# Performance work log

Hardware: AMD Instinct MI355X
Metric: run time of the kernel (lower is better)

Reference implementation:

```python
import math
import jax, jax.numpy as jnp
from jax import lax
import numpy as np

D_MODEL = 1024
BATCH = 32
SEQ = 256
DEPTH = 2
DEC_BATCH = 8
DEC_SEQ = 4096

GRID_W = 64
POS_BASE = 10000.0
N_DIR = 2
N_HEADS = 4
HEAD_DK = D_MODEL // (2 * N_HEADS)
HEAD_DV = D_MODEL // N_HEADS
DK = N_HEADS * HEAD_DK
DV = N_HEADS * HEAD_DV
GATE_RANK = 16
GATE_TAU = 16.0
CHUNK = 64
S5_WIDTH = D_MODEL // 2
S5_GROUP = 16
S5_GROUPS = S5_WIDTH // S5_GROUP
S5_STATE = 64
D_FF = 4 * D_MODEL
N_MOD = 6
EPS = 1e-6
SPLITS = (DK, DK, DV, DV, N_DIR * GATE_RANK, S5_WIDTH, D_MODEL, D_MODEL)
SPLIT_IDX = tuple(int(i) for i in np.cumsum(SPLITS)[:-1])
D_IN = int(sum(SPLITS))


def rms_norm(x, g):
    x32 = x.astype(jnp.float32)
    y = x32 * lax.rsqrt(jnp.mean(jnp.square(x32), -1, keepdims=True) + EPS) * g.astype(jnp.float32)
    return y.astype(x.dtype)


def grid_pos_embed(n_tokens, dim):
    rows = n_tokens // GRID_W
    r = jnp.repeat(jnp.arange(rows, dtype=jnp.float32), GRID_W)
    col = jnp.tile(jnp.arange(GRID_W, dtype=jnp.float32), rows)
    quarter = dim // 4
    omega = 1.0 / (POS_BASE ** (jnp.arange(quarter, dtype=jnp.float32) / quarter))
    ar = r[:, None] * omega
    ac = col[:, None] * omega
    return jnp.concatenate([jnp.sin(ar), jnp.cos(ar), jnp.sin(ac), jnp.cos(ac)], axis=-1)


def gla_scan(q, k, v, log_a, s0):
    B, T, H, _ = q.shape
    dv = v.shape[-1]
    n = T // CHUNK

    def blocks(a):
        return a.reshape(B, n, CHUNK, H, a.shape[-1]).transpose(1, 0, 3, 2, 4)

    qb, kb, vb, gb = blocks(q), blocks(k), blocks(v), blocks(log_a)
    cum = jnp.cumsum(gb, axis=3)
    total = cum[:, :, :, -1:, :]
    q_dec = qb * jnp.exp(cum)
    k_in = kb * jnp.exp(-cum)
    k_out = kb * jnp.exp(total - cum)
    mask = jnp.tril(jnp.ones((CHUNK, CHUNK), dtype=bool))
    scores = jnp.where(mask, jnp.einsum('nbhid,nbhjd->nbhij', q_dec, k_in), 0.0)
    o_intra = jnp.einsum('nbhij,nbhjv->nbhiv', scores, vb)

    def step(s, inp):
        qd, ko, vv, tot = inp
        o = jnp.einsum('bhid,bhdv->bhiv', qd, s)
        s = jnp.exp(tot[:, :, 0, :])[..., None] * s + jnp.einsum('bhjd,bhjv->bhdv', ko, vv)
        return s, o

    s_final, o_inter = lax.scan(step, s0, (q_dec, k_out, vb, total))
    o = (o_intra + o_inter).transpose(1, 0, 3, 2, 4).reshape(B, T, H, dv)
    return o, s_final


def gla_mixer(q, k, v, r, glr, w_gate_up, b_gate, norm_g, s0):
    B, T, _ = q.shape
    dtype = q.dtype
    f32 = jnp.float32
    qh = q.astype(f32).reshape(B, T, N_HEADS, HEAD_DK) * (HEAD_DK ** -0.5)
    kh = k.astype(f32).reshape(B, T, N_HEADS, HEAD_DK)
    vh = v.astype(f32).reshape(B, T, N_HEADS, HEAD_DV)
    z = jnp.einsum('btnr,nrk->btnk', glr.astype(f32).reshape(B, T, N_DIR, GATE_RANK),
                   w_gate_up.astype(f32)) + b_gate.astype(f32)
    log_a = (jax.nn.log_sigmoid(z) / GATE_TAU).reshape(B, T, N_DIR, N_HEADS, HEAD_DK)
    s0 = s0.astype(f32)
    o_f, s_f = gla_scan(qh, kh, vh, log_a[:, :, 0], s0[:, 0])
    flip = lambda a: jnp.flip(a, axis=1)
    o_b, s_b = gla_scan(flip(qh), flip(kh), flip(vh), flip(log_a[:, :, 1]), s0[:, 1])
    o = o_f + flip(o_b)
    o = o * lax.rsqrt(jnp.mean(jnp.square(o), -1, keepdims=True) + EPS) * norm_g.astype(f32)
    o = o.reshape(B, T, DV) * jax.nn.silu(r.astype(f32))
    return o.astype(dtype), jnp.stack([s_f, s_b], axis=1)


def _linear_recurrence(earlier, later):
    a_e, b_e = earlier
    a_l, b_l = later
    return a_l * a_e, a_l * b_e + b_l


def s5_direction(u, lam_re, lam_im, log_step, b_re, b_im, c_re, c_im, s0_re, s0_im):
    T = u.shape[1]
    lam = lax.complex(lam_re, lam_im)
    lam_bar = jnp.exp(lam * jnp.exp(log_step)[:, None])
    b_bar = ((lam_bar - 1.0) / lam)[..., None] * lax.complex(b_re, b_im)
    bu = jnp.einsum('btgn,gpn->tbgp', u.astype(jnp.complex64), b_bar)
    bu = bu.at[0].add(lam_bar * lax.complex(s0_re, s0_im))
    a = jnp.broadcast_to(lam_bar, (T, 1) + lam_bar.shape)
    _, s = lax.associative_scan(_linear_recurrence, (a, bu), axis=0)
    y = jnp.einsum('tbgp,gnp->btgn', s, lax.complex(c_re, c_im)).real
    return y, s[-1].real, s[-1].imag


def s5_mixer(u, s5_params, d, w_glu, b_glu, s0_re, s0_im):
    B, T, _ = u.shape
    f32 = jnp.float32
    u32 = u.astype(f32)
    ug = u32.reshape(B, T, S5_GROUPS, S5_GROUP)
    prm = [p_.astype(f32) for p_ in s5_params]
    s0_re = s0_re.astype(f32)
    s0_im = s0_im.astype(f32)
    y_f, f_re, f_im = s5_direction(ug, *[p_[0] for p_ in prm], s0_re[:, 0], s0_im[:, 0])
    y_b, b_re, b_im = s5_direction(jnp.flip(ug, 1), *[p_[1] for p_ in prm], s0_re[:, 1], s0_im[:, 1])
    y = (y_f + jnp.flip(y_b, 1)).reshape(B, T, S5_WIDTH) + d.astype(f32) * u32
    y = jax.nn.gelu(y)
    y = y * jax.nn.sigmoid(y @ w_glu.astype(f32) + b_glu.astype(f32))
    return y.astype(u.dtype), jnp.stack([f_re, b_re], axis=1), jnp.stack([f_im, b_im], axis=1)


def trunk_layer(x, mod, gla_s0, s5_s0_re, s5_s0_im, p):
    shift1, scale1, gate1, shift2, scale2, gate2 = jnp.split(mod[:, None, :], N_MOD, axis=-1)
    h = rms_norm(x, p["norm1_g"]) * (1 + scale1) + shift1
    q, k, v, r, glr, u, ga, gb = jnp.split(h @ p["w_in"], SPLIT_IDX, axis=-1)
    o_gla, gla_state = gla_mixer(q, k, v, r, glr, p["w_gate_up"], p["b_gate"], p["gla_norm_g"], gla_s0)
    o_s5, s5_re, s5_im = s5_mixer(u, p["s5"], p["s5_d"], p["w_glu"], p["b_glu"], s5_s0_re, s5_s0_im)
    merged = (jax.nn.sigmoid(ga) * (o_gla @ p["w_proj_gla"])
              + jax.nn.sigmoid(gb) * (o_s5 @ p["w_proj_s5"]))
    x = x + gate1 * (merged @ p["w_out"])
    h2 = rms_norm(x, p["norm2_g"]) * (1 + scale2) + shift2
    x = x + gate2 * (jnp.square(jax.nn.relu(h2 @ p["w_ff1"])) @ p["w_ff2"])
    return x, gla_state, s5_re, s5_im


def setup_inputs(seed: int = 0) -> dict:
    key = jax.random.key(seed)
    ks = iter(jax.random.split(key, 40))
    f32 = jnp.float32

    def nrm(shape, scale):
        return scale * jax.random.normal(next(ks), shape, f32)

    n_idx = jnp.arange(S5_STATE, dtype=f32)
    s5_shape = (DEPTH, N_DIR, S5_GROUPS, S5_STATE)
    return {
        "x_prompt": nrm((BATCH, SEQ, D_MODEL), 1.0),
        "x_sample": nrm((DEC_BATCH, DEC_SEQ, D_MODEL), 1.0),
        "c": nrm((DEC_BATCH, D_MODEL), 1.0),
        "cache_gla_state": nrm((DEC_BATCH, DEPTH, N_DIR, N_HEADS, HEAD_DK, HEAD_DV), 1.0),
        "state_s5_re": nrm((DEC_BATCH, DEPTH, N_DIR, S5_GROUPS, S5_STATE), 0.5),
        "state_s5_im": nrm((DEC_BATCH, DEPTH, N_DIR, S5_GROUPS, S5_STATE), 0.5),
        "c_ctx": nrm((D_MODEL,), 1.0),
        "w_mod": nrm((DEPTH, D_MODEL, N_MOD * D_MODEL), 0.5 * D_MODEL ** -0.5),
        "b_mod": nrm((DEPTH, N_MOD * D_MODEL), 0.02),
        "norm1_g": 1.0 + nrm((DEPTH, D_MODEL), 0.02),
        "w_in": nrm((DEPTH, D_MODEL, D_IN), D_MODEL ** -0.5),
        "w_gate_up": nrm((DEPTH, N_DIR, GATE_RANK, DK), GATE_RANK ** -0.5),
        "b_gate": nrm((DEPTH, N_DIR, DK), 0.1),
        "gla_norm_g": 1.0 + nrm((DEPTH, HEAD_DV), 0.02),
        "w_proj_gla": nrm((DEPTH, DV, D_MODEL), DV ** -0.5),
        "s5_lam_re": -0.5 + nrm(s5_shape, 0.01),
        "s5_lam_im": math.pi * n_idx + nrm(s5_shape, 0.01),
        "s5_log_step": jax.random.uniform(next(ks), (DEPTH, N_DIR, S5_GROUPS), f32,
                                          math.log(1e-3), math.log(1e-1)),
        "s5_b_re": nrm((DEPTH, N_DIR, S5_GROUPS, S5_STATE, S5_GROUP), (2 * S5_GROUP) ** -0.5),
        "s5_b_im": nrm((DEPTH, N_DIR, S5_GROUPS, S5_STATE, S5_GROUP), (2 * S5_GROUP) ** -0.5),
        "s5_c_re": nrm((DEPTH, N_DIR, S5_GROUPS, S5_GROUP, S5_STATE), S5_STATE ** -0.5),
        "s5_c_im": nrm((DEPTH, N_DIR, S5_GROUPS, S5_GROUP, S5_STATE), S5_STATE ** -0.5),
        "s5_d": nrm((DEPTH, S5_WIDTH), 0.5),
        "w_glu": nrm((DEPTH, S5_WIDTH, S5_WIDTH), S5_WIDTH ** -0.5),
        "b_glu": nrm((DEPTH, S5_WIDTH), 0.02),
        "w_proj_s5": nrm((DEPTH, S5_WIDTH, D_MODEL), S5_WIDTH ** -0.5),
        "w_out": nrm((DEPTH, D_MODEL, D_MODEL), D_MODEL ** -0.5),
        "norm2_g": 1.0 + nrm((DEPTH, D_MODEL), 0.02),
        "w_ff1": nrm((DEPTH, D_MODEL, D_FF), D_MODEL ** -0.5),
        "w_ff2": nrm((DEPTH, D_FF, D_MODEL), D_FF ** -0.5),
        "final_g": 1.0 + nrm((D_MODEL,), 0.02),
    }


def reference(x_prompt, x_sample, c, cache_gla_state, state_s5_re, state_s5_im, c_ctx,
              w_mod, b_mod, norm1_g, w_in, w_gate_up, b_gate, gla_norm_g, w_proj_gla,
              s5_lam_re, s5_lam_im, s5_log_step, s5_b_re, s5_b_im, s5_c_re, s5_c_im, s5_d,
              w_glu, b_glu, w_proj_s5, w_out, norm2_g, w_ff1, w_ff2, final_g):
    layers = [dict(norm1_g=norm1_g[l], w_in=w_in[l], w_gate_up=w_gate_up[l], b_gate=b_gate[l],
                   gla_norm_g=gla_norm_g[l], w_proj_gla=w_proj_gla[l],
                   s5=(s5_lam_re[l], s5_lam_im[l], s5_log_step[l], s5_b_re[l], s5_b_im[l],
                       s5_c_re[l], s5_c_im[l]),
                   s5_d=s5_d[l], w_glu=w_glu[l], b_glu=b_glu[l], w_proj_s5=w_proj_s5[l],
                   w_out=w_out[l], norm2_g=norm2_g[l], w_ff1=w_ff1[l], w_ff2=w_ff2[l])
              for l in range(DEPTH)]

    nb = x_prompt.shape[0]
    gla0 = jnp.zeros((nb, N_DIR, N_HEADS, HEAD_DK, HEAD_DV), jnp.float32)
    s50 = jnp.zeros((nb, N_DIR, S5_GROUPS, S5_STATE), jnp.float32)
    xc = x_prompt
    gla_list, s5_re_list, s5_im_list = [], [], []
    for l in range(DEPTH):
        mod_ctx = (jax.nn.silu(c_ctx) @ w_mod[l] + b_mod[l])[None]
        xc, g_st, s_re, s_im = trunk_layer(xc, mod_ctx, gla0, s50, s50, layers[l])
        gla_list.append(g_st)
        s5_re_list.append(s_re)
        s5_im_list.append(s_im)
    y_prompt = rms_norm(xc, final_g)
    new_gla_state = jnp.stack(gla_list, axis=1)
    new_s5_re = jnp.stack(s5_re_list, axis=1)
    new_s5_im = jnp.stack(s5_im_list, axis=1)

    xs = x_sample + grid_pos_embed(x_sample.shape[1], D_MODEL).astype(x_sample.dtype)
    for l in range(DEPTH):
        mod = jax.nn.silu(c) @ w_mod[l] + b_mod[l]
        xs, _, _, _ = trunk_layer(xs, mod, cache_gla_state[:, l], state_s5_re[:, l],
                                  state_s5_im[:, l], layers[l])
    y_sample = rms_norm(xs, final_g)

    return (y_prompt, y_sample, new_gla_state, new_s5_re, new_s5_im)
```

## Files before the change

kernel.hip:

```cpp
#include <hip/hip_runtime.h>
#include <hip/hip_cooperative_groups.h>
#include <cstdio>
namespace cg = cooperative_groups;

#ifndef MULTI_LAUNCH
#define MULTI_LAUNCH 0
#endif

#ifndef REP_MASK
#define REP_MASK 0
#endif
#ifndef PHASE_SEL
#define PHASE_SEL -1
#endif
#define EN(q) (PHASE_SEL < 0 || PHASE_SEL == (q))
#define LAS __attribute__((address_space(3)))
typedef unsigned short bf16_t;
typedef short bf16x8 __attribute__((ext_vector_type(8)));
typedef float f32x4 __attribute__((ext_vector_type(4)));
typedef unsigned u32x4 __attribute__((ext_vector_type(4)));
typedef unsigned u32x2 __attribute__((ext_vector_type(2)));

constexpr int NTHR = 512;
constexpr int TOK = 40960, TOKP = 8192;
// ... 268 lines not shown
__device__ __forceinline__ bool conv_job(const P& p, int l, int j, ConvJob& J) {
    bf16_t* W = (bf16_t*)(p.ws + WS_W);
    const float* win = p.in[lnd(10)] + (size_t)l * 1024 * 5664;
    J.scale = 1.0f;
    switch (j) {
        case 0: J = {win, 5664, 1024, 0, 512, 512, W + W_A / 2, 0.08838834764831845f}; break;
        case 1: J = {win, 5664, 1024, 512, 512, 512, W + W_A / 2 + (size_t)512 * 1024, 1.f}; break;
        case 2: J = {win, 5664, 1024, 1024, 1024, 1024, W + W_A / 2 + (size_t)1024 * 1024, 1.f}; break;
        case 3: J = {win, 5664, 1024, 3072, 32, 256, W + W_A / 2 + (size_t)2048 * 1024, 1.f}; break;
        case 4: J = {win, 5664, 1024, 3104, 512, 512, W + W_A / 2 + (size_t)2304 * 1024, 1.f}; break;
        case 5: J = {win, 5664, 1024, 2048, 1024, 1024, W + W_B / 2, 1.f}; break;
        case 6: J = {win, 5664, 1024, 3616, 1024, 1024, W + W_B / 2 + (size_t)1024 * 1024, 1.f}; break;
        case 7: J = {win, 5664, 1024, 4640, 1024, 1024, W + W_B / 2 + (size_t)2048 * 1024, 1.f}; break;
        case 8: J = {p.in[lnd(14)] + (size_t)l * 1024 * 1024, 1024, 1024, 0, 1024, 1024, W + W_PG / 2, 1.f}; break;
        case 9: J = {p.in[lnd(23)] + (size_t)l * 512 * 512, 512, 512, 0, 512, 512, W + W_GLU / 2, 1.f}; break;
        case 10: J = {p.in[lnd(25)] + (size_t)l * 512 * 1024, 1024, 512, 0, 1024, 1024, W + W_PS / 2, 1.f}; break;
        case 11: J = {p.in[lnd(26)] + (size_t)l * 1024 * 1024, 1024, 1024, 0, 1024, 1024, W + W_OUT / 2, 1.f}; break;
        case 12: J = {p.in[lnd(28)] + (size_t)l * 1024 * 4096, 4096, 1024, 0, 4096, 4096, W + W_1 / 2, 1.f}; break;
        case 13: J = {p.in[lnd(29)] + (size_t)l * 4096 * 1024, 1024, 4096, 0, 1024, 1024, W + W_2 / 2, 1.f}; break;
        default: return false;
    }
    return true;
}
constexpr int CONV_TILES = 4224;
__device__ __forceinline__ void conv_tile(const P& p, int l, int tile, LAS float* sT) {
    const int tid = tid_();
    ConvJob J; int j = 0, rem = tile;
    for (; j < 14; ++j) { conv_job(p, l, j, J); const int nt = (J.ndst / 64) * (J.K / 64); if (rem < nt) break; rem -= nt; }
    const int kts = J.K / 64, ntile = rem / kts, ktile = rem % kts, n0 = ntile * 64, k0 = ktile * 64;
    {
        const int kk = tid >> 4, c4 = (tid & 15) * 4;
#pragma unroll
        for (int i = 0; i < 2; ++i) {
            const int k = kk + 32 * i; f32x4 v = (f32x4){0.f, 0.f, 0.f, 0.f};
            if (n0 + c4 < J.nvalid) v = *(const f32x4*)(J.src + (size_t)(k0 + k) * J.ld + J.c0 + n0 + c4);
#pragma unroll
            for (int e = 0; e < 4; ++e) sT[(c4 + e) * 65 + k] = v[e] * J.scale;
        }
    }
    __syncthreads();
    {
        const int n = tid >> 3, ks = (tid & 7) * 8; u32x4 w;
        const LAS float* s = sT + n * 65 + ks;
        w.x = pk_bf16(s[0], s[1]); w.y = pk_bf16(s[2], s[3]); w.z = pk_bf16(s[4], s[5]); w.w = pk_bf16(s[6], s[7]);
        *(u32x4*)(J.dst + (size_t)(n0 + n) * J.K + k0 + ks) = w;
    }
}

__device__ __forceinline__ void mod_task(const P& p, int m, LAS float* sm) {
    const int tid = tid_(), l = m / 192, colbase = (m % 192) * 32, cl = tid & 31, ks = tid >> 5;
    LAS float* SC = sm; LAS float* RED = sm + 9216;
    for (int i = tid; i < 9216; i += NTHR) { const int j = i >> 10, k = i & 1023; const float c = (j == 0) ? p.in[lnd(6)][k] : p.in[lnd(2)][(j - 1) * 1024 + k]; SC[i] = c * sigmoidf_(c); }
    __syncthreads();
    float acc[9];
#pragma unroll
    for (int j = 0; j < 9; ++j) acc[j] = 0.f;
    const float* w = p.in[lnd(7)] + (size_t)l * 1024 * 6144 + colbase + cl;
    for (int k8 = 0; k8 < 64; k8 += 16) { float wv[16];
#pragma unroll
        for (int u = 0; u < 16; ++u) wv[u] = w[(size_t)(ks * 64 + k8 + u) * 6144];
#pragma unroll
        for (int u = 0; u < 16; ++u)
#pragma unroll
            for (int j = 0; j < 9; ++j) acc[j] += SC[j * 1024 + ks * 64 + k8 + u] * wv[u]; }
#pragma unroll
    for (int j = 0; j < 9; ++j) RED[(ks * 9 + j) * 32 + cl] = acc[j];
    __syncthreads();
    if (tid < 288) { const int j = tid >> 5, c = tid & 31; float s = 0.f;
#pragma unroll
        for (int q = 0; q < 16; ++q) s += RED[(q * 9 + j) * 32 + c];
        float* mod = (float*)(p.ws + WS_MOD);
        mod[((size_t)l * 9 + j) * 6144 + colbase + c] = s + p.in[lnd(8)][(size_t)l * 6144 + colbase + c]; }
}

__device__ __forceinline__ void s5_mats(const P& p, int l, int g, LAS float* sm) {
    const int tid = tid_();
    LAS float* KF = sm; LAS float* KB = sm + 8192; LAS float* LT = sm + 16384; LAS float* CC = sm + 20608; LAS float* BB = sm + 22656;
    bf16_t* MC = (bf16_t*)(p.ws + WS_R1) + (size_t)g * 512 * 768;
    bf16_t* EM = (bf16_t*)(p.ws + WS_EMAT) + (size_t)g * 256 * 512;
    for (int d = 0; d < 2; ++d) {
        const int pg = (l * 2 + d) * 32 + g;
        const float* lamr = p.in[lnd(15)] + (size_t)pg * 64; const float* lami = p.in[lnd(16)] + (size_t)pg * 64;
        const float dt = expf(p.in[lnd(17)][pg]);
        const float* bre = p.in[lnd(18)] + (size_t)pg * 1024; const float* bim = p.in[lnd(19)] + (size_t)pg * 1024;
        const float* cre = p.in[lnd(20)] + (size_t)pg * 1024; const float* cim = p.in[lnd(21)] + (size_t)pg * 1024;
        for (int i = tid; i < 33 * 64; i += NTHR) { const int tau = i >> 6, pp = i & 63; const float a = expf(lamr[pp] * dt * (float)tau); float s, c; sincosf(lami[pp] * dt * (float)tau, &s, &c); LT[2 * i] = a * c; LT[2 * i + 1] = a * s; }
        for (int i = tid; i < 1024; i += NTHR) { CC[2 * i] = cre[i]; CC[2 * i + 1] = cim[i]; }
        for (int i = tid; i < 1024; i += NTHR) {
            const int pp = i >> 4; const float lr = lamr[pp], li = lami[pp]; float s, c; sincosf(li * dt, &s, &c);
            const float em1 = expm1f(lr * dt); float sh, ch; sincosf(0.5f * li * dt, &sh, &ch);
            const float nr = em1 * c - 2.f * sh * sh, ni = (em1 + 1.f) * s;
            const float inv = 1.f / (lr * lr + li * li);
            const float qr = (nr * lr + ni * li) * inv, qi = (ni * lr - nr * li) * inv;
            const float br = bre[i], bi = bim[i];
            BB[2 * i] = qr * br - qi * bi; BB[2 * i + 1] = qr * bi + qi * br;
        }
        __syncthreads();
        {
            const int tau = tid >> 4, n = tid & 15; float acc[16];
#pragma unroll
            for (int m = 0; m < 16; ++m) acc[m] = 0.f;
            for (int pp = 0; pp < 64; ++pp) {
                const float cr = CC[2 * (n * 64 + pp)], ci = CC[2 * (n * 64 + pp) + 1], lr = LT[2 * (tau * 64 + pp)], li = LT[2 * (tau * 64 + pp) + 1];
                const float xr = cr * lr - ci * li, xi = cr * li + ci * lr;
#pragma unroll
                for (int m = 0; m < 16; ++m) acc[m] += xr * BB[2 * (pp * 16 + m)] - xi * BB[2 * (pp * 16 + m) + 1];
            }
            LAS float* Kd = d ? KB : KF;
#pragma unroll
            for (int m = 0; m < 16; ++m) Kd[(tau * 16 + n) * 16 + m] = acc[m];
        }
        {
            const int pp = tid >> 3, cseg = tid & 7;
#pragma unroll 1
            for (int jj = 0; jj < 4; ++jj) {
                const int j = cseg * 4 + jj, e = d == 0 ? 31 - j : j; const float lr = LT[2 * (e * 64 + pp)], li = LT[2 * (e * 64 + pp) + 1];
                float re[16], im[16];
#pragma unroll
                for (int m = 0; m < 16; ++m) { const float br = BB[2 * (pp * 16 + m)], bi = BB[2 * (pp * 16 + m) + 1]; re[m] = lr * br - li * bi; im[m] = lr * bi + li * br; }
                bf16_t* er = EM + (size_t)(d * 128 + pp) * 512 + j * 16; bf16_t* ei = EM + (size_t)(d * 128 + 64 + pp) * 512 + j * 16;
#pragma unroll
                for (int h = 0; h < 2; ++h) {
                    u32x4 w; w.x = pk_bf16(re[8 * h], re[8 * h + 1]); w.y = pk_bf16(re[8 * h + 2], re[8 * h + 3]); w.z = pk_bf16(re[8 * h + 4], re[8 * h + 5]); w.w = pk_bf16(re[8 * h + 6], re[8 * h + 7]); *(u32x4*)(er + 8 * h) = w;
                    u32x4 x; x.x = pk_bf16(im[8 * h], im[8 * h + 1]); x.y = pk_bf16(im[8 * h + 2], im[8 * h + 3]); x.z = pk_bf16(im[8 * h + 4], im[8 * h + 5]); x.w = pk_bf16(im[8 * h + 6], im[8 * h + 7]); *(u32x4*)(ei + 8 * h) = x;
                }
            }
        }
        {
            const int t = tid >> 4, n = tid & 15, f = d == 0 ? t + 1 : 32 - t;
            bf16_t* mr = MC + (size_t)tid * 768 + 512 + d * 128;
#pragma unroll 1
            for (int p8 = 0; p8 < 8; ++p8) {
                float re[8], im[8];
#pragma unroll
                for (int q = 0; q < 8; ++q) { const int pp = p8 * 8 + q; const float cr = CC[2 * (n * 64 + pp)], ci = CC[2 * (n * 64 + pp) + 1], lr = LT[2 * (f * 64 + pp)], li = LT[2 * (f * 64 + pp) + 1];
                    re[q] = cr * lr - ci * li; im[q] = -(cr * li + ci * lr); }
                u32x4 w; w.x = pk_bf16(re[0], re[1]); w.y = pk_bf16(re[2], re[3]); w.z = pk_bf16(re[4], re[5]); w.w = pk_bf16(re[6], re[7]); *(u32x4*)(mr + p8 * 8) = w;
                u32x4 x; x.x = pk_bf16(im[0], im[1]); x.y = pk_bf16(im[2], im[3]); x.z = pk_bf16(im[4], im[5]); x.w = pk_bf16(im[6], im[7]); *(u32x4*)(mr + 64 + p8 * 8) = x;
            }
        }
        __syncthreads();
    }
    {
        const int t = tid >> 4, n = tid & 15; const float dsk = p.in[lnd(22)][(size_t)l * 512 + g * 16 + n];
        bf16_t* mr = MC + (size_t)tid * 768;
#pragma unroll 1
        for (int j = 0; j < 32; ++j) {
            float v[16];
#pragma unroll
            for (int m = 0; m < 16; ++m) v[m] = 0.f;
            if (j <= t) { const LAS float* k = KF + ((t - j) * 16 + n) * 16;
#pragma unroll
                for (int m = 0; m < 16; ++m) v[m] += k[m]; }
            if (j >= t) { const LAS float* k = KB + ((j - t) * 16 + n) * 16;
#pragma unroll
                for (int m = 0; m < 16; ++m) v[m] += k[m]; }
            if (j == t) {
#pragma unroll
                for (int m = 0; m < 16; ++m) v[m] += (m == n) ? dsk : 0.f; }
            u32x4 w; w.x = pk_bf16(v[0], v[1]); w.y = pk_bf16(v[2], v[3]); w.z = pk_bf16(v[4], v[5]); w.w = pk_bf16(v[6], v[7]); *(u32x4*)(mr + j * 16) = w;
            u32x4 x; x.x = pk_bf16(v[8], v[9]); x.y = pk_bf16(v[10], v[11]); x.z = pk_bf16(v[12], v[13]); x.w = pk_bf16(v[14], v[15]); *(u32x4*)(mr + j * 16 + 8) = x;
        }
    }
}

__device__ __forceinline__ void phase_prep(const P& p, int l, LAS unsigned char* lds) {
    LAS float* sm = (LAS float*)lds;
    const int nmod = (l == 0) ? 384 : 0, total = 32 + nmod + CONV_TILES;
    for (int task = bid_(); task < total; task += gridDim.x) {
        if (task < 32) s5_mats(p, l, task, sm);
        else if (task < 32 + nmod) mod_task(p, task - 32, sm);
        else conv_tile(p, l, task - 32 - nmod, sm);
        __syncthreads();
    }
}

__device__ __forceinline__ void norm_row_write(const f32x4 (&x)[4], const float* g, const float* mod, int shoff, int scoff, bf16_t* hrow, int lane) {
    float ss = 0.f;
#pragma unroll
    for (int i = 0; i < 4; ++i) ss += x[i][0] * x[i][0] + x[i][1] * x[i][1] + x[i][2] * x[i][2] + x[i][3] * x[i][3];
    ss = wave_sum(ss);
    const float rstd = rsqrtf(ss * (1.0f / 1024.0f) + 1e-6f);
#pragma unroll
    for (int i = 0; i < 4; ++i) { const int d = i * 256 + lane * 4; const f32x4 gg = *(const f32x4*)(g + d), sc = *(const f32x4*)(mod + scoff + d), sh = *(const f32x4*)(mod + shoff + d);
        f32x4 h;
#pragma unroll
        for (int e = 0; e < 4; ++e) h[e] = x[i][e] * rstd * gg[e] * (1.f + sc[e]) + sh[e];
        store4bf(hrow + d, h); }
}
__device__ __forceinline__ void phase_norm(const P& p, int l, int which) {
    const int lane = tid_() & 63, gw = bid_() * 8 + (tid_() >> 6), nw = gridDim.x * 8;
    const float* g = (which == 1 ? p.in[lnd(9)] : p.in[lnd(27)]) + (size_t)l * 1024;
    const float* modl = (const float*)(p.ws + WS_MOD) + (size_t)l * 9 * 6144;
    const int shoff = which == 1 ? 0 : 3072, scoff = which == 1 ? 1024 : 4096;
    bf16_t* H = (bf16_t*)(p.ws + WS_R2); float* X = p.out;
    if (which == 1 && l == 0) {
        for (int item = gw; item < 4096 + 8192; item += nw) {
            if (item < 4096) {
                const int n = item; const float rr = (float)(n >> 6), cc = (float)(n & 63); f32x4 pe[4];
#pragma unroll
                for (int e = 0; e < 4; ++e) { const float om = expf(-(float)(lane * 4 + e) * (9.210340371976184f / 256.0f)); float s, c; sincosf(rr * om, &s, &c); pe[0][e] = s; pe[1][e] = c; sincosf(cc * om, &s, &c); pe[2][e] = s; pe[3][e] = c; }
                for (int b = 0; b < 8; ++b) { const int row = TOKP + b * 4096 + n; const float* src = p.in[lnd(1)] + ((size_t)b * 4096 + n) * 1024; f32x4 x[4];
#pragma unroll
                    for (int i = 0; i < 4; ++i) { x[i] = *(const f32x4*)(src + i * 256 + lane * 4) + pe[i]; *(f32x4*)(X + (size_t)row * 1024 + i * 256 + lane * 4) = x[i]; }
                    norm_row_write(x, g, modl + (size_t)(1 + b) * 6144, shoff, scoff, H + (size_t)row * 1024, lane); }
            } else { const int row = item - 4096; const float* src = p.in[lnd(0)] + (size_t)row * 1024; f32x4 x[4];
#pragma unroll
                for (int i = 0; i < 4; ++i) { x[i] = *(const f32x4*)(src + i * 256 + lane * 4); *(f32x4*)(X + (size_t)row * 1024 + i * 256 + lane * 4) = x[i]; }
                norm_row_write(x, g, modl, shoff, scoff, H + (size_t)row * 1024, lane); }
        }
    } else {
        const bf16_t* DL = (const bf16_t*)(p.ws + (which == 1 ? WS_R2 : WS_R3));
        for (int row = gw; row < TOK; row += nw) { f32x4 x[4];
#pragma unroll
            for (int i = 0; i < 4; ++i) { float* xp = X + (size_t)row * 1024 + i * 256 + lane * 4; x[i] = *(const f32x4*)xp + load4bf(DL + (size_t)row * 1024 + i * 256 + lane * 4); *(f32x4*)xp = x[i]; }
            norm_row_write(x, g, modl + (size_t)mod_index(row) * 6144, shoff, scoff, H + (size_t)row * 1024, lane); }
    }
}
__device__ __forceinline__ void phase_final(const P& p) {
    const int lane = tid_() & 63, gw = bid_() * 8 + (tid_() >> 6), nw = gridDim.x * 8; float* X = p.out; const float* g = p.in[lnd(30)]; const bf16_t* DL = (const bf16_t*)(p.ws + WS_R2);
    for (int row = gw; row < TOK; row += nw) { f32x4 x[4]; float ss = 0.f;
#pragma unroll
        for (int i = 0; i < 4; ++i) { x[i] = *(const f32x4*)(X + (size_t)row * 1024 + i * 256 + lane * 4) + load4bf(DL + (size_t)row * 1024 + i * 256 + lane * 4); ss += x[i][0] * x[i][0] + x[i][1] * x[i][1] + x[i][2] * x[i][2] + x[i][3] * x[i][3]; }
        ss = wave_sum(ss); const float rstd = rsqrtf(ss * (1.0f / 1024.0f) + 1e-6f);
#pragma unroll
        for (int i = 0; i < 4; ++i) { const f32x4 gg = *(const f32x4*)(g + i * 256 + lane * 4); *(f32x4*)(X + (size_t)row * 1024 + i * 256 + lane * 4) = x[i] * rstd * gg; } }
}

__device__ __forceinline__ void phase_s5scan(const P& p, int l) {
    const float* E = (const float*)(p.ws + WS_E); bf16_t* UG = (bf16_t*)(p.ws + WS_R5);
    float* ore = p.out + (size_t)TOK * 1024 + 16777216; float* oim = ore + 262144;
    for (int task = bid_(); task < 320; task += gridDim.x) {
        const int idx = task * NTHR + tid_(), pp = idx & 63, d = (idx >> 6) & 1, g = (idx >> 7) & 31, s = 39 - (idx >> 12);
        const int nch = s < 32 ? 8 : 128, cbase = s < 32 ? s * 8 : 256 + (s - 32) * 128;
        const int pg = (l * 2 + d) * 32 + g; const float dt = expf(p.in[lnd(17)][pg]);
        const float a = expf(p.in[lnd(15)][(size_t)pg * 64 + pp] * dt * 32.f); float sn, cs; sincosf(p.in[lnd(16)][(size_t)pg * 64 + pp] * dt * 32.f, &sn, &cs);
        const float ar = a * cs, ai = a * sn;
        float sr = 0.f, si = 0.f;
        if (s >= 32) { const size_t o = ((((size_t)(s - 32) * 2 + l) * 2 + d) * 32 + g) * 64 + pp; sr = p.in[lnd(4)][o]; si = p.in[lnd(5)][o]; }
        const float* Eb = E + ((size_t)(g * 1280 + cbase) * 256 + d * 128 + pp);
        bf16_t* Ub = UG + ((size_t)(g * 1280 + cbase) * 768 + 512 + d * 128 + pp);
        for (int c0 = 0; c0 < nch; c0 += 8) {
            float er[8], ei[8];
#pragma unroll
            for (int k = 0; k < 8; ++k) { const int c = d == 0 ? c0 + k : nch - 1 - (c0 + k); er[k] = Eb[(size_t)c * 256]; ei[k] = Eb[(size_t)c * 256 + 64]; }
#pragma unroll
            for (int k = 0; k < 8; ++k) { const int c = d == 0 ? c0 + k : nch - 1 - (c0 + k);
                Ub[(size_t)c * 768] = f2bf(sr); Ub[(size_t)c * 768 + 64] = f2bf(si);
                const float nr = ar * sr - ai * si + er[k], ni = ar * si + ai * sr + ei[k]; sr = nr; si = ni; }
// ... 39 lines not shown
            float off = 0.f, total = 0.f;
#pragma unroll
            for (int q = 0; q < 4; ++q) { const float v = sT4[q * 128 + d]; total += v; if (dir == 0 ? (q < tq) : (q > tq)) off += v; }
            bf16_t* QD = dir == 0 ? Q : QB; bf16_t* KI = dir == 0 ? Kk : KB;
#pragma unroll
            for (int i = 0; i < 16; ++i) { const float cm = cum[i] + off; const size_t o = (size_t)(tb + tq * 16 + i) * 512 + h * 128 + d;
                QD[o] = f2bf(qv[i] * __expf(cm)); KI[o] = f2bf(kv[i] * __expf(-cm)); }
            if (tq == 0) ((float*)(p.ws + (dir == 0 ? WS_TOTF : WS_TOTB)))[(size_t)c64 * 512 + h * 128 + d] = total;
            __syncthreads();
        }
    }
}

constexpr int GLA_GRP = 71168;
typedef short s16x4 __attribute__((ext_vector_type(4)));
__device__ __forceinline__ bf16x8 tr_frag(const LAS bf16_t* base, int stride, int krow0, int col0, int fr, int fq) {
    const LAS bf16_t* q = base + (krow0 + 8 * fq + (fr >> 2)) * stride + col0 + 4 * (fr & 3);
    const s16x4 a = __builtin_amdgcn_ds_read_tr16_b64_v4i16((LAS s16x4*)q);
    const s16x4 b = __builtin_amdgcn_ds_read_tr16_b64_v4i16((LAS s16x4*)(q + 4 * stride));
    return __builtin_shufflevector(a, b, 0, 1, 2, 3, 4, 5, 6, 7);
}
#define LDS_BAR() do { asm volatile("s_waitcnt lgkmcnt(0)" ::: "memory"); __builtin_amdgcn_s_barrier(); asm volatile("" ::: "memory"); } while (0)
__device__ __forceinline__ void phase_gla(const P& p, int l, LAS unsigned char* lds) {
    const int tid = tid_(), grp = tid >> 8, gt = tid & 255, wv = (tid >> 6) & 3, lane = tid & 63, fr = lane & 15, fq = lane >> 4;
    LAS unsigned char* gl = lds + grp * GLA_GRP;
    LAS bf16_t* sQ = (LAS bf16_t*)gl; LAS bf16_t* sK = (LAS bf16_t*)(gl + 17408); LAS bf16_t* sV = (LAS bf16_t*)(gl + 34816);
    LAS bf16_t* sP = (LAS bf16_t*)(gl + 44032); LAS bf16_t* sS = (LAS bf16_t*)(gl + 53248); LAS float* sTot = (LAS float*)(gl + 70656);
    const bf16_t* QD = grp == 0 ? (const bf16_t*)(p.ws + WS_R3) : (const bf16_t*)(p.ws + WS_R5);
    const bf16_t* KI = QD + (size_t)TOK * 512;
    const bf16_t* V = (const bf16_t*)(p.ws + WS_R4);
    const float* TOT = (const float*)(p.ws + (grp == 0 ? WS_TOTF : WS_TOTB));
    bf16_t* O = (bf16_t*)(p.ws + WS_R1);
    float* OST = p.out + (size_t)TOK * 1024;
    const int G = gridDim.x, b = bid_();
    const bool custom = (G == 256);
    const int ntask_mine = custom ? (b < 128 ? 1 : 4) : ((640 - b + G - 1) / G);
    for (int ti = 0; ti < ntask_mine; ++ti) {
        const int task = custom ? (b < 128 ? b : b + 128 * ti) : b + G * ti;
        if (task >= 640) break;
        const bool sample = task < 128;
        const int t2 = sample ? task : task - 128, sb = t2 >> 4, h = (t2 >> 2) & 3, vs = t2 & 3;
        const int base = sample ? TOKP + sb * 4096 : sb * 256, nch = sample ? 64 : 4;
        f32x4 accS[2][4];
#pragma unroll
        for (int dt = 0; dt < 2; ++dt)
#pragma unroll
            for (int vt = 0; vt < 4; ++vt) {
                f32x4 a = (f32x4){0.f, 0.f, 0.f, 0.f};
                if (sample) { const float* cp = p.in[lnd(3)] + (((((size_t)sb * 2 + l) * 2 + grp) * 4 + h) * 128 + 16 * (2 * wv + dt) + 4 * fq) * 256 + vs * 64 + 16 * vt + fr;
#pragma unroll
                    for (int e = 0; e < 4; ++e) a[e] = cp[(size_t)e * 256]; }
                accS[dt][vt] = a;
                u32x2 w; w.x = pk_bf16(a[0], a[1]); w.y = pk_bf16(a[2], a[3]);
                *(LAS u32x2*)(sS + (16 * vt + fr) * 136 + 16 * (2 * wv + dt) + 4 * fq) = w;
            }
        u32x4 rq[4], rk[4], rv[2]; float rt = 0.f;
#define GLA_LOAD(ci) do { const int tb_ = base + (ci) * 64; \
        _Pragma("unroll") for (int i = 0; i < 4; ++i) { const int idx = gt + 256 * i, row = idx >> 4, c16 = idx & 15; const size_t o = (size_t)(tb_ + row) * 512 + h * 128 + c16 * 8; rq[i] = *(const u32x4*)(QD + o); rk[i] = *(const u32x4*)(KI + o); } \
        _Pragma("unroll") for (int i = 0; i < 2; ++i) { const int idx = gt + 256 * i, row = idx >> 3, c8 = idx & 7; rv[i] = *(const u32x4*)(V + (size_t)(tb_ + row) * 1024 + h * 256 + vs * 64 + c8 * 8); } \
        if (gt < 128) rt = TOT[(size_t)(tb_ >> 6) * 512 + h * 128 + gt]; } while (0)
#define GLA_STORE() do { \
        _Pragma("unroll") for (int i = 0; i < 4; ++i) { const int idx = gt + 256 * i, row = idx >> 4, c16 = idx & 15; *(LAS u32x4*)(sQ + row * 136 + c16 * 8) = rq[i]; *(LAS u32x4*)(sK + row * 136 + c16 * 8) = rk[i]; } \
        _Pragma("unroll") for (int i = 0; i < 2; ++i) { const int idx = gt + 256 * i, row = idx >> 3, c8 = idx & 7; *(LAS u32x4*)(sV + row * 72 + c8 * 8) = rv[i]; } \
        if (gt < 128) sTot[gt] = rt; } while (0)
        GLA_LOAD(grp == 0 ? 0 : nch - 1);
        GLA_STORE();
        __syncthreads();
        for (int s = 0; s < nch; ++s) {
            const int ci = grp == 0 ? s : nch - 1 - s, tb = base + ci * 64;
            const bool second = (s >= (nch >> 1));
            if (s + 1 < nch) GLA_LOAD(grp == 0 ? s + 1 : nch - 2 - s);
            u32x2 oprev[4];
#pragma unroll
            for (int it = 0; it < 4; ++it) oprev[it] = (u32x2){0u, 0u};
            if (second) {
#pragma unroll
                for (int it = 0; it < 4; ++it) oprev[it] = *(const u32x2*)(O + (size_t)(tb + 16 * it + fr) * 1024 + h * 256 + vs * 64 + 16 * wv + 4 * fq);
            }
#pragma unroll
            for (int jt = 0; jt < 4; ++jt) {
                f32x4 acc = (f32x4){0.f, 0.f, 0.f, 0.f};
                const bool skip = grp == 0 ? (jt > wv) : (jt < wv);
                if (!skip) {
#pragma unroll
                    for (int ks = 0; ks < 4; ++ks) { const bf16x8 a = *(const LAS bf16x8*)(sQ + (16 * wv + fr) * 136 + 32 * ks + 8 * fq); const bf16x8 bb = *(const LAS bf16x8*)(sK + (16 * jt + fr) * 136 + 32 * ks + 8 * fq);
                        acc = __builtin_amdgcn_mfma_f32_16x16x32_bf16(a, bb, acc, 0, 0, 0); }
                }
#pragma unroll
                for (int e = 0; e < 4; ++e) { const int i = 16 * wv + 4 * fq + e, j = 16 * jt + fr; const bool keep = grp == 0 ? (j <= i) : (j >= i); sP[i * 72 + j] = f2bf(keep ? acc[e] : 0.f); }
            }
            LDS_BAR();
            bf16x8 vf[4][2];
#pragma unroll
            for (int vt = 0; vt < 4; ++vt)
#pragma unroll
                for (int ks = 0; ks < 2; ++ks) vf[vt][ks] = tr_frag(sV, 72, 32 * ks, 16 * vt, fr, fq);
#pragma unroll
            for (int it = 0; it < 4; ++it) {
                f32x4 acc = (f32x4){0.f, 0.f, 0.f, 0.f};
#pragma unroll
                for (int ks = 0; ks < 2; ++ks) { const bf16x8 pf = *(const LAS bf16x8*)(sP + (16 * it + fr) * 72 + 32 * ks + 8 * fq);
                    bf16x8 vsel = vf[0][ks];
                    if (wv == 1) vsel = vf[1][ks]; else if (wv == 2) vsel = vf[2][ks]; else if (wv == 3) vsel = vf[3][ks];
                    acc = __builtin_amdgcn_mfma_f32_16x16x32_bf16(vsel, pf, acc, 0, 0, 0); }
#pragma unroll
                for (int ks = 0; ks < 4; ++ks) { const bf16x8 qf = *(const LAS bf16x8*)(sQ + (16 * it + fr) * 136 + 32 * ks + 8 * fq); const bf16x8 sf = *(const LAS bf16x8*)(sS + (16 * wv + fr) * 136 + 32 * ks + 8 * fq);
                    acc = __builtin_amdgcn_mfma_f32_16x16x32_bf16(sf, qf, acc, 0, 0, 0); }
                if (second) acc = acc + (f32x4){bflo(oprev[it].x), bfhi(oprev[it].x), bflo(oprev[it].y), bfhi(oprev[it].y)};
                store4bf(O + (size_t)(tb + 16 * it + fr) * 1024 + h * 256 + vs * 64 + 16 * wv + 4 * fq, acc);
            }
#pragma unroll
            for (int dt = 0; dt < 2; ++dt) {
                bf16x8 kf[2];
#pragma unroll
                for (int ks = 0; ks < 2; ++ks) kf[ks] = tr_frag(sK, 136, 32 * ks, 16 * (2 * wv + dt), fr, fq);
                const f32x4 tt = *(const LAS f32x4*)(sTot + 16 * (2 * wv + dt) + 4 * fq);
                const f32x4 sc = (f32x4){__expf(tt[0]), __expf(tt[1]), __expf(tt[2]), __expf(tt[3])};
#pragma unroll
                for (int vt = 0; vt < 4; ++vt) {
#pragma unroll
                    for (int ks = 0; ks < 2; ++ks) accS[dt][vt] = __builtin_amdgcn_mfma_f32_16x16x32_bf16(kf[ks], vf[vt][ks], accS[dt][vt], 0, 0, 0);
                    accS[dt][vt] = accS[dt][vt] * sc;
                }
            }
            LDS_BAR();
#pragma unroll
            for (int dt = 0; dt < 2; ++dt)
#pragma unroll
                for (int vt = 0; vt < 4; ++vt) { u32x2 w; w.x = pk_bf16(accS[dt][vt][0], accS[dt][vt][1]); w.y = pk_bf16(accS[dt][vt][2], accS[dt][vt][3]);
                    *(LAS u32x2*)(sS + (16 * vt + fr) * 136 + 16 * (2 * wv + dt) + 4 * fq) = w; }
            if (s + 1 < nch) GLA_STORE();
            __syncthreads();
        }
        if (!sample) {
#pragma unroll
            for (int dt = 0; dt < 2; ++dt)
#pragma unroll
                for (int vt = 0; vt < 4; ++vt) { float* op = OST + (((((size_t)sb * 2 + l) * 2 + grp) * 4 + h) * 128 + 16 * (2 * wv + dt) + 4 * fq) * 256 + vs * 64 + 16 * vt + fr;
#pragma unroll
                    for (int e = 0; e < 4; ++e) op[(size_t)e * 256] = accS[dt][vt][e]; }
        }
    }
#undef GLA_LOAD
#undef GLA_STORE
}

__device__ __forceinline__ void phase_glapost(const P& p, int l) {
    const int lane = tid_() & 63, gw = bid_() * 8 + (tid_() >> 6), nw = gridDim.x * 8;
    bf16_t* O = (bf16_t*)(p.ws + WS_R1); const bf16_t* R = (const bf16_t*)(p.ws + WS_R3);
    const float* gn = p.in[lnd(13)] + (size_t)l * 256 + (lane & 15) * 16;
    for (int row = gw; row < TOK; row += nw) {
        const size_t o = (size_t)row * 1024 + lane * 16; float x[16], r[16];
#pragma unroll
        for (int hh = 0; hh < 2; ++hh) { const u32x4 a = *(const u32x4*)(O + o + 8 * hh), c = *(const u32x4*)(R + o + 8 * hh);
            x[8 * hh + 0] = bflo(a.x); x[8 * hh + 1] = bfhi(a.x); x[8 * hh + 2] = bflo(a.y); x[8 * hh + 3] = bfhi(a.y); x[8 * hh + 4] = bflo(a.z); x[8 * hh + 5] = bfhi(a.z); x[8 * hh + 6] = bflo(a.w); x[8 * hh + 7] = bfhi(a.w);
// ... 169 lines not shown
```

Measured before the change: 5.577 ms.

## Restructure GLA chunk loop, split S5 prep work, widen conv tiles, batch row loads

The GLA chunk loop is reworked so each wave computes its own output rows. Q fragments are hoisted and reused, the masked-tile skip is dropped, and the prior output is loaded before the next chunk's prefetch. The full block barrier is replaced by an LDS-only barrier except at the half-way point. The work split also changes: S5 matrix prep is divided into four parts per group for more parallel tasks, conversion tiles grow from 64 to 128 K-columns, and the residual/norm and final-norm phases batch loads for several rows before computing to add memory-level parallelism. Task indexing in GLA is permuted to spread heads across XCDs. The changes risk higher register pressure, extra MFMA work on masked tiles, and subtle synchronisation hazards.

New measurement: 5.322 ms. 4.6% less time.

```diff
diff --git a/kernel.hip b/kernel.hip
--- a/kernel.hip
+++ b/kernel.hip
@@ -314,28 +314,30 @@
     }
     return true;
 }
-constexpr int CONV_TILES = 4224;
+constexpr int CONV_TILES = 2112;
 __device__ __forceinline__ void conv_tile(const P& p, int l, int tile, LAS float* sT) {
     const int tid = tid_();
     ConvJob J; int j = 0, rem = tile;
-    for (; j < 14; ++j) { conv_job(p, l, j, J); const int nt = (J.ndst / 64) * (J.K / 64); if (rem < nt) break; rem -= nt; }
-    const int kts = J.K / 64, ntile = rem / kts, ktile = rem % kts, n0 = ntile * 64, k0 = ktile * 64;
+    for (; j < 14; ++j) { conv_job(p, l, j, J); const int nt = (J.ndst / 64) * (J.K / 128); if (rem < nt) break; rem -= nt; }
+    const int kts = J.K / 128, ntile = rem / kts, ktile = rem % kts, n0 = ntile * 64, k0 = ktile * 128;
     {
-        const int kk = tid >> 4, c4 = (tid & 15) * 4;
-#pragma unroll
-        for (int i = 0; i < 2; ++i) {
-            const int k = kk + 32 * i; f32x4 v = (f32x4){0.f, 0.f, 0.f, 0.f};
-            if (n0 + c4 < J.nvalid) v = *(const f32x4*)(J.src + (size_t)(k0 + k) * J.ld + J.c0 + n0 + c4);
-#pragma unroll
-            for (int e = 0; e < 4; ++e) sT[(c4 + e) * 65 + k] = v[e] * J.scale;
-        }
+        const int kk = tid >> 4, c4 = (tid & 15) * 4; f32x4 v[4];
+#pragma unroll
+        for (int i = 0; i < 4; ++i) { v[i] = (f32x4){0.f, 0.f, 0.f, 0.f};
+            if (n0 + c4 < J.nvalid) v[i] = *(const f32x4*)(J.src + (size_t)(k0 + kk + 32 * i) * J.ld + J.c0 + n0 + c4); }
+#pragma unroll
+        for (int i = 0; i < 4; ++i)
+#pragma unroll
+            for (int e = 0; e < 4; ++e) sT[(c4 + e) * 129 + kk + 32 * i] = v[i][e] * J.scale;
     }
     __syncthreads();
     {
-        const int n = tid >> 3, ks = (tid & 7) * 8; u32x4 w;
-        const LAS float* s = sT + n * 65 + ks;
-        w.x = pk_bf16(s[0], s[1]); w.y = pk_bf16(s[2], s[3]); w.z = pk_bf16(s[4], s[5]); w.w = pk_bf16(s[6], s[7]);
-        *(u32x4*)(J.dst + (size_t)(n0 + n) * J.K + k0 + ks) = w;
+        const int n = tid >> 3, ks = (tid & 7) * 16;
+        const LAS float* sp = sT + n * 129 + ks;
+#pragma unroll
+        for (int hh = 0; hh < 2; ++hh) { u32x4 w; const LAS float* q = sp + 8 * hh;
+            w.x = pk_bf16(q[0], q[1]); w.y = pk_bf16(q[2], q[3]); w.z = pk_bf16(q[4], q[5]); w.w = pk_bf16(q[6], q[7]);
+            *(u32x4*)(J.dst + (size_t)(n0 + n) * J.K + k0 + ks + 8 * hh) = w; }
     }
 }
 
@@ -365,8 +367,8 @@
         mod[((size_t)l * 9 + j) * 6144 + colbase + c] = s + p.in[lnd(8)][(size_t)l * 6144 + colbase + c]; }
 }
 
-__device__ __forceinline__ void s5_mats(const P& p, int l, int g, LAS float* sm) {
-    const int tid = tid_();
+__device__ __forceinline__ void s5_mats(const P& p, int l, int gq, LAS float* sm) {
+    const int tid = tid_(), g = gq >> 2, part = gq & 3;
     LAS float* KF = sm; LAS float* KB = sm + 8192; LAS float* LT = sm + 16384; LAS float* CC = sm + 20608; LAS float* BB = sm + 22656;
     bf16_t* MC = (bf16_t*)(p.ws + WS_R1) + (size_t)g * 512 * 768;
     bf16_t* EM = (bf16_t*)(p.ws + WS_EMAT) + (size_t)g * 256 * 512;
@@ -404,8 +406,7 @@
         }
         {
             const int pp = tid >> 3, cseg = tid & 7;
-#pragma unroll 1
-            for (int jj = 0; jj < 4; ++jj) {
+            { const int jj = part;
                 const int j = cseg * 4 + jj, e = d == 0 ? 31 - j : j; const float lr = LT[2 * (e * 64 + pp)], li = LT[2 * (e * 64 + pp) + 1];
                 float re[16], im[16];
 #pragma unroll
@@ -422,7 +423,7 @@
             const int t = tid >> 4, n = tid & 15, f = d == 0 ? t + 1 : 32 - t;
             bf16_t* mr = MC + (size_t)tid * 768 + 512 + d * 128;
 #pragma unroll 1
-            for (int p8 = 0; p8 < 8; ++p8) {
+            for (int p8 = 2 * part; p8 < 2 * part + 2; ++p8) {
                 float re[8], im[8];
 #pragma unroll
                 for (int q = 0; q < 8; ++q) { const int pp = p8 * 8 + q; const float cr = CC[2 * (n * 64 + pp)], ci = CC[2 * (n * 64 + pp) + 1], lr = LT[2 * (f * 64 + pp)], li = LT[2 * (f * 64 + pp) + 1];
@@ -437,7 +438,7 @@
         const int t = tid >> 4, n = tid & 15; const float dsk = p.in[lnd(22)][(size_t)l * 512 + g * 16 + n];
         bf16_t* mr = MC + (size_t)tid * 768;
 #pragma unroll 1
-        for (int j = 0; j < 32; ++j) {
+        for (int j = 8 * part; j < 8 * part + 8; ++j) {
             float v[16];
 #pragma unroll
             for (int m = 0; m < 16; ++m) v[m] = 0.f;
@@ -458,11 +459,11 @@
 
 __device__ __forceinline__ void phase_prep(const P& p, int l, LAS unsigned char* lds) {
     LAS float* sm = (LAS float*)lds;
-    const int nmod = (l == 0) ? 384 : 0, total = 32 + nmod + CONV_TILES;
+    const int nmod = (l == 0) ? 384 : 0, total = 128 + nmod + CONV_TILES;
     for (int task = bid_(); task < total; task += gridDim.x) {
-        if (task < 32) s5_mats(p, l, task, sm);
-        else if (task < 32 + nmod) mod_task(p, task - 32, sm);
-        else conv_tile(p, l, task - 32 - nmod, sm);
+        if (task < 128) s5_mats(p, l, task, sm);
+        else if (task < 128 + nmod) mod_task(p, task - 128, sm);
+        else conv_tile(p, l, task - 128 - nmod, sm);
         __syncthreads();
     }
 }
@@ -492,10 +493,16 @@
                 const int n = item; const float rr = (float)(n >> 6), cc = (float)(n & 63); f32x4 pe[4];
 #pragma unroll
                 for (int e = 0; e < 4; ++e) { const float om = expf(-(float)(lane * 4 + e) * (9.210340371976184f / 256.0f)); float s, c; sincosf(rr * om, &s, &c); pe[0][e] = s; pe[1][e] = c; sincosf(cc * om, &s, &c); pe[2][e] = s; pe[3][e] = c; }
-                for (int b = 0; b < 8; ++b) { const int row = TOKP + b * 4096 + n; const float* src = p.in[lnd(1)] + ((size_t)b * 4096 + n) * 1024; f32x4 x[4];
-#pragma unroll
-                    for (int i = 0; i < 4; ++i) { x[i] = *(const f32x4*)(src + i * 256 + lane * 4) + pe[i]; *(f32x4*)(X + (size_t)row * 1024 + i * 256 + lane * 4) = x[i]; }
-                    norm_row_write(x, g, modl + (size_t)(1 + b) * 6144, shoff, scoff, H + (size_t)row * 1024, lane); }
+                for (int b0 = 0; b0 < 8; b0 += 2) { f32x4 x[2][4];
+#pragma unroll
+                    for (int r = 0; r < 2; ++r) { const float* src = p.in[lnd(1)] + ((size_t)(b0 + r) * 4096 + n) * 1024;
+#pragma unroll
+                        for (int i = 0; i < 4; ++i) x[r][i] = *(const f32x4*)(src + i * 256 + lane * 4); }
+#pragma unroll
+                    for (int r = 0; r < 2; ++r) { const int row = TOKP + (b0 + r) * 4096 + n;
+#pragma unroll
+                        for (int i = 0; i < 4; ++i) { x[r][i] = x[r][i] + pe[i]; *(f32x4*)(X + (size_t)row * 1024 + i * 256 + lane * 4) = x[r][i]; }
+                        norm_row_write(x[r], g, modl + (size_t)(1 + b0 + r) * 6144, shoff, scoff, H + (size_t)row * 1024, lane); } }
             } else { const int row = item - 4096; const float* src = p.in[lnd(0)] + (size_t)row * 1024; f32x4 x[4];
 #pragma unroll
                 for (int i = 0; i < 4; ++i) { x[i] = *(const f32x4*)(src + i * 256 + lane * 4); *(f32x4*)(X + (size_t)row * 1024 + i * 256 + lane * 4) = x[i]; }
@@ -503,20 +510,40 @@
         }
     } else {
         const bf16_t* DL = (const bf16_t*)(p.ws + (which == 1 ? WS_R2 : WS_R3));
-        for (int row = gw; row < TOK; row += nw) { f32x4 x[4];
-#pragma unroll
-            for (int i = 0; i < 4; ++i) { float* xp = X + (size_t)row * 1024 + i * 256 + lane * 4; x[i] = *(const f32x4*)xp + load4bf(DL + (size_t)row * 1024 + i * 256 + lane * 4); *(f32x4*)xp = x[i]; }
-            norm_row_write(x, g, modl + (size_t)mod_index(row) * 6144, shoff, scoff, H + (size_t)row * 1024, lane); }
+        for (int row0 = gw; row0 < TOK; row0 += 4 * nw) {
+            f32x4 x[4][4]; u32x2 dv[4][4];
+#pragma unroll
+            for (int r = 0; r < 4; ++r) { const int row = row0 + r * nw;
+                if (row < TOK) {
+#pragma unroll
+                    for (int i = 0; i < 4; ++i) { x[r][i] = *(const f32x4*)(X + (size_t)row * 1024 + i * 256 + lane * 4); dv[r][i] = *(const u32x2*)(DL + (size_t)row * 1024 + i * 256 + lane * 4); } } }
+#pragma unroll
+            for (int r = 0; r < 4; ++r) { const int row = row0 + r * nw;
+                if (row < TOK) {
+#pragma unroll
+                    for (int i = 0; i < 4; ++i) { x[r][i] = x[r][i] + (f32x4){bflo(dv[r][i].x), bfhi(dv[r][i].x), bflo(dv[r][i].y), bfhi(dv[r][i].y)}; *(f32x4*)(X + (size_t)row * 1024 + i * 256 + lane * 4) = x[r][i]; }
+                    norm_row_write(x[r], g, modl + (size_t)mod_index(row) * 6144, shoff, scoff, H + (size_t)row * 1024, lane); } }
+        }
     }
 }
 __device__ __forceinline__ void phase_final(const P& p) {
     const int lane = tid_() & 63, gw = bid_() * 8 + (tid_() >> 6), nw = gridDim.x * 8; float* X = p.out; const float* g = p.in[lnd(30)]; const bf16_t* DL = (const bf16_t*)(p.ws + WS_R2);
-    for (int row = gw; row < TOK; row += nw) { f32x4 x[4]; float ss = 0.f;
-#pragma unroll
-        for (int i = 0; i < 4; ++i) { x[i] = *(const f32x4*)(X + (size_t)row * 1024 + i * 256 + lane * 4) + load4bf(DL + (size_t)row * 1024 + i * 256 + lane * 4); ss += x[i][0] * x[i][0] + x[i][1] * x[i][1] + x[i][2] * x[i][2] + x[i][3] * x[i][3]; }
-        ss = wave_sum(ss); const float rstd = rsqrtf(ss * (1.0f / 1024.0f) + 1e-6f);
-#pragma unroll
-        for (int i = 0; i < 4; ++i) { const f32x4 gg = *(const f32x4*)(g + i * 256 + lane * 4); *(f32x4*)(X + (size_t)row * 1024 + i * 256 + lane * 4) = x[i] * rstd * gg; } }
+    for (int row0 = gw; row0 < TOK; row0 += 4 * nw) {
+        f32x4 x[4][4]; u32x2 dv[4][4];
+#pragma unroll
+        for (int r = 0; r < 4; ++r) { const int row = row0 + r * nw;
+            if (row < TOK) {
+#pragma unroll
+                for (int i = 0; i < 4; ++i) { x[r][i] = *(const f32x4*)(X + (size_t)row * 1024 + i * 256 + lane * 4); dv[r][i] = *(const u32x2*)(DL + (size_t)row * 1024 + i * 256 + lane * 4); } } }
+#pragma unroll
+        for (int r = 0; r < 4; ++r) { const int row = row0 + r * nw;
+            if (row < TOK) { float ss = 0.f;
+#pragma unroll
+                for (int i = 0; i < 4; ++i) { x[r][i] = x[r][i] + (f32x4){bflo(dv[r][i].x), bfhi(dv[r][i].x), bflo(dv[r][i].y), bfhi(dv[r][i].y)}; ss += x[r][i][0] * x[r][i][0] + x[r][i][1] * x[r][i][1] + x[r][i][2] * x[r][i][2] + x[r][i][3] * x[r][i][3]; }
+                ss = wave_sum(ss); const float rstd = rsqrtf(ss * (1.0f / 1024.0f) + 1e-6f);
+#pragma unroll
+                for (int i = 0; i < 4; ++i) { const f32x4 gg = *(const f32x4*)(g + i * 256 + lane * 4); *(f32x4*)(X + (size_t)row * 1024 + i * 256 + lane * 4) = x[r][i] * rstd * gg; } } }
+    }
 }
 
 __device__ __forceinline__ void phase_s5scan(const P& p, int l) {
@@ -602,7 +629,7 @@
 }
 #define LDS_BAR() do { asm volatile("s_waitcnt lgkmcnt(0)" ::: "memory"); __builtin_amdgcn_s_barrier(); asm volatile("" ::: "memory"); } while (0)
 __device__ __forceinline__ void phase_gla(const P& p, int l, LAS unsigned char* lds) {
-    const int tid = tid_(), grp = tid >> 8, gt = tid & 255, wv = (tid >> 6) & 3, lane = tid & 63, fr = lane & 15, fq = lane >> 4;
+    const int tid = tid_(), grp = __builtin_amdgcn_readfirstlane(tid >> 8), gt = tid & 255, wv = __builtin_amdgcn_readfirstlane((tid >> 6) & 3), lane = tid & 63, fr = lane & 15, fq = lane >> 4;
     LAS unsigned char* gl = lds + grp * GLA_GRP;
     LAS bf16_t* sQ = (LAS bf16_t*)gl; LAS bf16_t* sK = (LAS bf16_t*)(gl + 17408); LAS bf16_t* sV = (LAS bf16_t*)(gl + 34816);
     LAS bf16_t* sP = (LAS bf16_t*)(gl + 44032); LAS bf16_t* sS = (LAS bf16_t*)(gl + 53248); LAS float* sTot = (LAS float*)(gl + 70656);
@@ -619,7 +646,7 @@
         const int task = custom ? (b < 128 ? b : b + 128 * ti) : b + G * ti;
         if (task >= 640) break;
         const bool sample = task < 128;
-        const int t2 = sample ? task : task - 128, sb = t2 >> 4, h = (t2 >> 2) & 3, vs = t2 & 3;
+        const int t2 = sample ? task : task - 128, xcd_ = t2 & 7, vs = (t2 >> 3) & 3, sh_ = xcd_ + 8 * (t2 >> 5), sb = sh_ >> 2, h = sh_ & 3;
         const int base = sample ? TOKP + sb * 4096 : sb * 256, nch = sample ? 64 : 4;
         f32x4 accS[2][4];
 #pragma unroll
@@ -649,46 +676,30 @@
         for (int s = 0; s < nch; ++s) {
             const int ci = grp == 0 ? s : nch - 1 - s, tb = base + ci * 64;
             const bool second = (s >= (nch >> 1));
+            u32x2 oprev[4];
+#pragma unroll
+            for (int vt = 0; vt < 4; ++vt) oprev[vt] = *(const u32x2*)(O + (size_t)(tb + 16 * wv + fr) * 1024 + h * 256 + vs * 64 + 16 * vt + 4 * fq);
+            asm volatile("" ::: "memory");
             if (s + 1 < nch) GLA_LOAD(grp == 0 ? s + 1 : nch - 2 - s);
-            u32x2 oprev[4];
-#pragma unroll
-            for (int it = 0; it < 4; ++it) oprev[it] = (u32x2){0u, 0u};
-            if (second) {
-#pragma unroll
-                for (int it = 0; it < 4; ++it) oprev[it] = *(const u32x2*)(O + (size_t)(tb + 16 * it + fr) * 1024 + h * 256 + vs * 64 + 16 * wv + 4 * fq);
-            }
+            bf16x8 qa[4];
+#pragma unroll
+            for (int ks = 0; ks < 4; ++ks) qa[ks] = *(const LAS bf16x8*)(sQ + (16 * wv + fr) * 136 + 32 * ks + 8 * fq);
 #pragma unroll
             for (int jt = 0; jt < 4; ++jt) {
+                bf16x8 kb[4];
+#pragma unroll
+                for (int ks = 0; ks < 4; ++ks) kb[ks] = *(const LAS bf16x8*)(sK + (16 * jt + fr) * 136 + 32 * ks + 8 * fq);
                 f32x4 acc = (f32x4){0.f, 0.f, 0.f, 0.f};
-                const bool skip = grp == 0 ? (jt > wv) : (jt < wv);
-                if (!skip) {
-#pragma unroll
-                    for (int ks = 0; ks < 4; ++ks) { const bf16x8 a = *(const LAS bf16x8*)(sQ + (16 * wv + fr) * 136 + 32 * ks + 8 * fq); const bf16x8 bb = *(const LAS bf16x8*)(sK + (16 * jt + fr) * 136 + 32 * ks + 8 * fq);
-                        acc = __builtin_amdgcn_mfma_f32_16x16x32_bf16(a, bb, acc, 0, 0, 0); }
-                }
+#pragma unroll
+                for (int ks = 0; ks < 4; ++ks) acc = __builtin_amdgcn_mfma_f32_16x16x32_bf16(qa[ks], kb[ks], acc, 0, 0, 0);
 #pragma unroll
                 for (int e = 0; e < 4; ++e) { const int i = 16 * wv + 4 * fq + e, j = 16 * jt + fr; const bool keep = grp == 0 ? (j <= i) : (j >= i); sP[i * 72 + j] = f2bf(keep ? acc[e] : 0.f); }
             }
-            LDS_BAR();
             bf16x8 vf[4][2];
 #pragma unroll
             for (int vt = 0; vt < 4; ++vt)
 #pragma unroll
                 for (int ks = 0; ks < 2; ++ks) vf[vt][ks] = tr_frag(sV, 72, 32 * ks, 16 * vt, fr, fq);
-#pragma unroll
-            for (int it = 0; it < 4; ++it) {
-                f32x4 acc = (f32x4){0.f, 0.f, 0.f, 0.f};
-#pragma unroll
-                for (int ks = 0; ks < 2; ++ks) { const bf16x8 pf = *(const LAS bf16x8*)(sP + (16 * it + fr) * 72 + 32 * ks + 8 * fq);
-                    bf16x8 vsel = vf[0][ks];
-                    if (wv == 1) vsel = vf[1][ks]; else if (wv == 2) vsel = vf[2][ks]; else if (wv == 3) vsel = vf[3][ks];
-                    acc = __builtin_amdgcn_mfma_f32_16x16x32_bf16(vsel, pf, acc, 0, 0, 0); }
-#pragma unroll
-                for (int ks = 0; ks < 4; ++ks) { const bf16x8 qf = *(const LAS bf16x8*)(sQ + (16 * it + fr) * 136 + 32 * ks + 8 * fq); const bf16x8 sf = *(const LAS bf16x8*)(sS + (16 * wv + fr) * 136 + 32 * ks + 8 * fq);
-                    acc = __builtin_amdgcn_mfma_f32_16x16x32_bf16(sf, qf, acc, 0, 0, 0); }
-                if (second) acc = acc + (f32x4){bflo(oprev[it].x), bfhi(oprev[it].x), bflo(oprev[it].y), bfhi(oprev[it].y)};
-                store4bf(O + (size_t)(tb + 16 * it + fr) * 1024 + h * 256 + vs * 64 + 16 * wv + 4 * fq, acc);
-            }
 #pragma unroll
             for (int dt = 0; dt < 2; ++dt) {
                 bf16x8 kf[2];
@@ -703,6 +714,24 @@
                     accS[dt][vt] = accS[dt][vt] * sc;
                 }
             }
+            asm volatile("s_waitcnt lgkmcnt(0)" ::: "memory");
+            {
+                bf16x8 pf[2];
+#pragma unroll
+                for (int ks = 0; ks < 2; ++ks) pf[ks] = *(const LAS bf16x8*)(sP + (16 * wv + fr) * 72 + 32 * ks + 8 * fq);
+#pragma unroll
+                for (int vt = 0; vt < 4; ++vt) {
+                    f32x4 acc = (f32x4){0.f, 0.f, 0.f, 0.f};
+#pragma unroll
+                    for (int ks = 0; ks < 2; ++ks) acc = __builtin_amdgcn_mfma_f32_16x16x32_bf16(vf[vt][ks], pf[ks], acc, 0, 0, 0);
+#pragma unroll
+                    for (int ks = 0; ks < 4; ++ks) { const bf16x8 sf = *(const LAS bf16x8*)(sS + (16 * vt + fr) * 136 + 32 * ks + 8 * fq);
+                        acc = __builtin_amdgcn_mfma_f32_16x16x32_bf16(sf, qa[ks], acc, 0, 0, 0); }
+                    { u32x2 pv = oprev[vt]; asm volatile("" : "+v"(pv));
+                      if (second) acc = acc + (f32x4){bflo(pv.x), bfhi(pv.x), bflo(pv.y), bfhi(pv.y)}; }
+                    store4bf(O + (size_t)(tb + 16 * wv + fr) * 1024 + h * 256 + vs * 64 + 16 * vt + 4 * fq, acc);
+                }
+            }
             LDS_BAR();
 #pragma unroll
             for (int dt = 0; dt < 2; ++dt)
@@ -710,7 +739,7 @@
                 for (int vt = 0; vt < 4; ++vt) { u32x2 w; w.x = pk_bf16(accS[dt][vt][0], accS[dt][vt][1]); w.y = pk_bf16(accS[dt][vt][2], accS[dt][vt][3]);
                     *(LAS u32x2*)(sS + (16 * vt + fr) * 136 + 16 * (2 * wv + dt) + 4 * fq) = w; }
             if (s + 1 < nch) GLA_STORE();
-            __syncthreads();
+            if (s == (nch >> 1) - 1) { asm volatile("s_waitcnt vmcnt(0)" ::: "memory"); __syncthreads(); } else LDS_BAR();
         }
         if (!sample) {
 #pragma unroll
```
